# Kernel tuning notes

Hardware: AMD Instinct MI355X
Metric: run time of the kernel (lower is better)

Reference implementation:

```python
"""Two-layer hybrid decoder trunk (YOCO-style dual path).

Layer 0 (mixer A): macaron half-step SwiGLU -> HGRN2 gated linear recurrence with
state expansion (chunkwise form, learned lower-bounded forget gate, output gate)
-> macaron half-step SwiGLU.
After the last A layer, one shared K/V (RMS-normed, QK-normed keys, partial
rotary) is produced from the residual stream.
Layer 1 (mixer B): macaron half-step SwiGLU -> sliding-window (128) grouped-query
attention with learned per-head sinks, reading the shared K/V, computed in banded
128-query blocks -> macaron half-step SwiGLU.

Input x: (BATCH, SEQ, D_MODEL) float32. Output: (BATCH, SEQ, D_MODEL).
"""
import jax, jax.numpy as jnp
from jax import lax

D_MODEL = 1024
BATCH = 16
SEQ = 2048
DEPTH = 2

N_A_LAYERS = DEPTH // 2
N_B_LAYERS = DEPTH - N_A_LAYERS

D_FF = 2816
MACARON_WEIGHT = 0.5

HG_HEADS = 8
HG_DK = 128
HG_FD = HG_HEADS * HG_DK
HG_DV = D_MODEL // HG_HEADS
HG_CHUNK = 64

ATT_HEADS = 16
ATT_KV_HEADS = 2
ATT_GROUP = ATT_HEADS // ATT_KV_HEADS
ATT_HEAD_DIM = 64
WINDOW = 128
ATT_SCALE = ATT_HEAD_DIM ** -0.5

ROPE_THETA = 500000.0
ROT_DIM = ATT_HEAD_DIM // 4

EPS = 1e-6


def rms_norm(x, g):
    xf = x.astype(jnp.float32)
    y = xf * lax.rsqrt(jnp.mean(xf * xf, axis=-1, keepdims=True) + EPS)
    return (y * g.astype(jnp.float32)).astype(x.dtype)


def swiglu(h, w_gate_up, w_down):
    gate, up = jnp.split(h @ w_gate_up, 2, axis=-1)
    return (jax.nn.silu(gate) * up) @ w_down


def partial_rope(x, pos):
    half = ROT_DIM // 2
    inv_freq = jnp.power(ROPE_THETA, -jnp.arange(half, dtype=jnp.float32) * (2.0 / ROT_DIM))
    ang = pos.astype(jnp.float32)[:, None] * inv_freq[None, :]
    cos = jnp.cos(ang)[None, :, None, :]
    sin = jnp.sin(ang)[None, :, None, :]
    xf = x.astype(jnp.float32)
    x1 = xf[..., :half]
    x2 = xf[..., half:ROT_DIM]
    out = jnp.concatenate([x1 * cos - x2 * sin, x2 * cos + x1 * sin, xf[..., ROT_DIM:]], axis=-1)
    return out.astype(x.dtype)


def hgrn2_mixer(h, w_in, lower_bound, onorm_g, w_out):
    B, S, _ = h.shape
    n_chunks = S // HG_CHUNK
    proj = h @ w_in
    q, f, i, g = jnp.split(proj, [HG_FD, 2 * HG_FD, 2 * HG_FD + D_MODEL], axis=-1)
    q = jax.nn.silu(q.astype(jnp.float32))
    forget = lower_bound + (1.0 - lower_bound) * jax.nn.sigmoid(f.astype(jnp.float32))
    k = 1.0 - forget
    log_f = jnp.log(forget)

    def to_chunks(t, d):
        return t.reshape(B, n_chunks, HG_CHUNK, HG_HEADS, d).transpose(1, 0, 3, 2, 4)

    qc = to_chunks(q, HG_DK)
    kc = to_chunks(k, HG_DK)
    vc = to_chunks(i.astype(jnp.float32), HG_DV)
    lc = to_chunks(log_f, HG_DK)
    causal = jnp.tril(jnp.ones((HG_CHUNK, HG_CHUNK), dtype=bool))

    def step(state, inp):
        q_t, k_t, v_t, l_t = inp
        b = jnp.cumsum(l_t, axis=-2)
        b_end = b[..., -1:, :]
        q_e = q_t * jnp.exp(b)
        k_e = k_t * jnp.exp(-b)
        k_d = k_t * jnp.exp(b_end - b)
        scores = jnp.einsum('bhtk,bhsk->bhts', q_e, k_e)
        scores = jnp.where(causal, scores, 0.0)
        o = (jnp.einsum('bhtk,bhkv->bhtv', q_e, state)
             + jnp.einsum('bhts,bhsv->bhtv', scores, v_t))
        new_state = (jnp.exp(b_end)[..., 0, :, None] * state
                     + jnp.einsum('bhsk,bhsv->bhkv', k_d, v_t))
        return new_state, o

    state0 = jnp.zeros((B, HG_HEADS, HG_DK, HG_DV), dtype=jnp.float32)
    _, o = lax.scan(step, state0, (qc, kc, vc, lc))
    o = o.transpose(1, 0, 3, 2, 4).reshape(B, S, HG_HEADS, HG_DV)
    gate = jax.nn.silu(g.astype(jnp.float32)).reshape(B, S, HG_HEADS, HG_DV)
    o = rms_norm(o, onorm_g) * gate
    return o.reshape(B, S, D_MODEL).astype(h.dtype) @ w_out


def shared_kv(h, kv_norm_g, kv_w, k_norm_g, pos):
    B, S, _ = h.shape
    hn = rms_norm(h, kv_norm_g)
    k, v = jnp.split(hn @ kv_w, 2, axis=-1)
    k = k.reshape(B, S, ATT_KV_HEADS, ATT_HEAD_DIM)
    k = partial_rope(rms_norm(k, k_norm_g), pos)
    v = v.reshape(B, S, ATT_KV_HEADS, ATT_HEAD_DIM)
    return k, v


def swa_sink_mixer(h, k, v, w_q, q_norm_g, sinks, w_out, pos):
    B, S, _ = h.shape
    n_blocks = S // WINDOW
    q = (h @ w_q).reshape(B, S, ATT_HEADS, ATT_HEAD_DIM)
    q = partial_rope(rms_norm(q, q_norm_g), pos)
    qb = q.reshape(B, n_blocks, WINDOW, ATT_KV_HEADS, ATT_GROUP, ATT_HEAD_DIM).astype(jnp.float32)
    kb = k.reshape(B, n_blocks, WINDOW, ATT_KV_HEADS, ATT_HEAD_DIM).astype(jnp.float32)
    vb = v.reshape(B, n_blocks, WINDOW, ATT_KV_HEADS, ATT_HEAD_DIM).astype(jnp.float32)
    pad = jnp.zeros_like(kb[:, :1])
    k_band = jnp.concatenate([jnp.concatenate([pad, kb[:, :-1]], axis=1), kb], axis=2)
    v_band = jnp.concatenate([jnp.concatenate([pad, vb[:, :-1]], axis=1), vb], axis=2)
    scores = jnp.einsum('bnqkgd,bnskd->bnkgqs', qb, k_band) * ATT_SCALE
    q_pos = jnp.arange(S).reshape(n_blocks, WINDOW)[:, :, None]
    k_pos = (jnp.arange(n_blocks)[:, None] * WINDOW - WINDOW + jnp.arange(2 * WINDOW)[None, :])[:, None, :]
    delta = q_pos - k_pos
    allowed = (delta >= 0) & (delta < WINDOW) & (k_pos >= 0)
    scores = jnp.where(allowed[None, :, None, None], scores, -jnp.inf)
    sink = jnp.broadcast_to(
        sinks.astype(jnp.float32).reshape(ATT_KV_HEADS, ATT_GROUP)[None, None, :, :, None, None],
        scores.shape[:-1] + (1,))
    probs = jax.nn.softmax(jnp.concatenate([scores, sink], axis=-1), axis=-1)[..., :-1]
    o = jnp.einsum('bnkgqs,bnskd->bnqkgd', probs, v_band)
    o = o.reshape(B, S, ATT_HEADS * ATT_HEAD_DIM).astype(h.dtype)
    return o @ w_out


def setup_inputs(seed: int = 0) -> dict:
    key = jax.random.key(seed)
    ks = jax.random.split(key, 16)
    f32 = jnp.float32

    def w(k, shape, fan_in):
        return jax.random.normal(k, shape, f32) * (fan_in ** -0.5)

    def gain(k, shape):
        return 1.0 + 0.01 * jax.random.normal(k, shape, f32)

    return {
        "x": jax.random.normal(ks[0], (BATCH, SEQ, D_MODEL), f32),
        "ffn_norm_g": gain(ks[1], (DEPTH, 2, D_MODEL)),
        "ffn_w_gate_up": w(ks[2], (DEPTH, 2, D_MODEL, 2 * D_FF), D_MODEL),
        "ffn_w_down": w(ks[3], (DEPTH, 2, D_FF, D_MODEL), D_FF),
        "mix_norm_g": gain(ks[4], (DEPTH, D_MODEL)),
        "hgrn_w_in": w(ks[5], (N_A_LAYERS, D_MODEL, 2 * HG_FD + 2 * D_MODEL), D_MODEL),
        "hgrn_lb_logits": 0.1 * jax.random.normal(ks[6], (N_A_LAYERS + 1, HG_FD), f32),
        "hgrn_onorm_g": gain(ks[7], (N_A_LAYERS, HG_DV)),
        "hgrn_w_out": w(ks[8], (N_A_LAYERS, D_MODEL, D_MODEL), D_MODEL),
        "kv_norm_g": gain(ks[9], (D_MODEL,)),
        "kv_w": w(ks[10], (D_MODEL, 2 * ATT_KV_HEADS * ATT_HEAD_DIM), D_MODEL),
        "k_norm_g": gain(ks[11], (ATT_HEAD_DIM,)),
        "attn_w_q": w(ks[12], (N_B_LAYERS, D_MODEL, ATT_HEADS * ATT_HEAD_DIM), D_MODEL),
        "q_norm_g": gain(ks[13], (N_B_LAYERS, ATT_HEAD_DIM)),
        "attn_sinks": jax.random.normal(ks[14], (N_B_LAYERS, ATT_HEADS), f32),
        "attn_w_out": w(ks[15], (N_B_LAYERS, ATT_HEADS * ATT_HEAD_DIM, D_MODEL), ATT_HEADS * ATT_HEAD_DIM),
    }


def reference(x, ffn_norm_g, ffn_w_gate_up, ffn_w_down, mix_norm_g, hgrn_w_in, hgrn_lb_logits,
              hgrn_onorm_g, hgrn_w_out, kv_norm_g, kv_w, k_norm_g, attn_w_q, q_norm_g,
              attn_sinks, attn_w_out):
    pos = jnp.arange(x.shape[1])
    lower_bounds = jnp.cumsum(jax.nn.softmax(hgrn_lb_logits.astype(jnp.float32), axis=0), axis=0)
    h = x
    k_sh = None
    v_sh = None
    for layer in range(DEPTH):
        h = h + MACARON_WEIGHT * swiglu(rms_norm(h, ffn_norm_g[layer, 0]),
                                        ffn_w_gate_up[layer, 0], ffn_w_down[layer, 0])
        hn = rms_norm(h, mix_norm_g[layer])
        if layer < N_A_LAYERS:
            a = layer
            h = h + hgrn2_mixer(hn, hgrn_w_in[a], lower_bounds[a], hgrn_onorm_g[a], hgrn_w_out[a])
        else:
            b = layer - N_A_LAYERS
            h = h + swa_sink_mixer(hn, k_sh, v_sh, attn_w_q[b], q_norm_g[b], attn_sinks[b],
                                   attn_w_out[b], pos)
        h = h + MACARON_WEIGHT * swiglu(rms_norm(h, ffn_norm_g[layer, 1]),
                                        ffn_w_gate_up[layer, 1], ffn_w_down[layer, 1])
        if layer == N_A_LAYERS - 1:
            k_sh, v_sh = shared_kv(h, kv_norm_g, kv_w, k_norm_g, pos)
    return h
```

## Files before the change

### kernel.hip

```cpp
#include <hip/hip_runtime.h>
#include <hip/hip_cooperative_groups.h>
#include <cstdio>
#include <cstdint>
namespace cg = cooperative_groups;
namespace pg8 {
#define PG8_LAS __attribute__((address_space(3)))
typedef unsigned short bf16_t;
typedef short bf16x8 __attribute__((ext_vector_type(8)));
typedef float f32x4 __attribute__((ext_vector_type(4)));
typedef unsigned u32x4 __attribute__((ext_vector_type(4)));
constexpr int BM = 256, BK = 64, HALF = 128, HTB = HALF * BK * 2  , STAGE_BYTES = 8 * HTB, NXCD = 8, WGM = 4;

__host__ __device__ __forceinline__ int lds_byte(int r, int c) { const int st = (r >> 4) * 2 + (c >> 5), rr = r & 15, cc = c & 31, ob = rr * 64 + cc * 2; return st * 1024 + (ob ^ (((ob >> 9) & 1) << 5)); }
__host__ __device__ __forceinline__ void stage_rc(int b, int& R, int& C) { const int st = b / 1024, sb = b % 1024, swz = sb ^ (((sb >> 9) & 1) << 5); R = (st >> 1) * 16 + swz / 64; C = (st & 1) * 32 + (swz % 64) / 2; }
__host__ __device__ __forceinline__ int perm32(int rho) { const int n = rho >> 4, i = rho & 15; return 8 * (i >> 2) + 4 * n + (i & 3); }

struct Unit { int pm, pn; };
struct Gemm { const bf16_t* A; const bf16_t* Bt; int M, N, K; };

struct StaticOrder {
    int nM, nN, nwg, G, c;
    __host__ __device__ void init(int M, int N, int G_, int c_) { nM = M / BM; nN = N / BM; nwg = nM * nN; G = G_; c = c_; }
    __host__ __device__ bool next(int i, Unit& u) const {
        const long L = (long)i * G + c; if (L >= nwg) return false;
// ... 255 lines not shown
    bf16x8 At[4][2], B0[2][2], B1[2][2];
    const char* cA = (const char*)g.A + (size_t)cur.pm * tstep; const char* cB = (const char*)g.Bt + (size_t)cur.pn * tstep;
    S.a_ready(cur);
    if constexpr (SP2) {
        PG8_STAGE(PG8_SB(0, 0), cB, voffB); PG8_STAGE(PG8_SB(0, 1), cB + hstep, voffB); PG8_STAGE(PG8_SA(0, 0), cA, voffA); PG8_STAGE(PG8_SA(0, 1), cA + hstep, voffA);
        if (wr == 1) PG8_BAR;
        PG8_WAIT_V(2); PG8_BAR;
        PG8_STAGE(PG8_SB(1, 0), cB + kstep, voffB); PG8_STAGE(PG8_SA(1, 0), cA + kstep, voffA); PG8_STAGE(PG8_SB(1, 1), cB + hstep + kstep, voffB);
        PG8_WAIT_V(6); PG8_BAR;
    } else {
        PG8_STAGE(PG8_SB(0, 0), cB, voffB); PG8_STAGE(PG8_SA(0, 0), cA, voffA); PG8_STAGE(PG8_SB(0, 1), cB + hstep, voffB); PG8_STAGE(PG8_SA(0, 1), cA + hstep, voffA);
        if (wr == 1) PG8_BAR;
        PG8_WAIT_V(4); PG8_BAR;
        PG8_STAGE(PG8_SB(1, 0), cB + kstep, voffB); PG8_STAGE(PG8_SA(1, 0), cA + kstep, voffA); PG8_STAGE(PG8_SB(1, 1), cB + hstep + kstep, voffB);
        PG8_WAIT_V(6); PG8_BAR;
    }
    for (;;) {
        const bool has_next = S.next(ui + 1, nxt);
        const char* nA = has_next ? (const char*)g.A + (size_t)nxt.pm * tstep : cA; const char* nB = has_next ? (const char*)g.Bt + (size_t)nxt.pn * tstep : cB;
        for (int t = 0; t < nt; t += 2) {
            const bool last = (t == nt - 2);
            const char* a1 = cA + (size_t)(t + 1) * kstep;
            const char* a2 = last ? nA : cA + (size_t)(t + 2) * kstep; const char* b2 = last ? nB : cB + (size_t)(t + 2) * kstep;
            const char* a3 = a2 + kstep; const char* b3 = b2 + kstep;
            if (last && has_next) S.a_ready(nxt);
            if constexpr (SP2) {
            PG8_LDB(B0, 0, 0); PG8_LDB(B1, 0, 1); PG8_SCHED; PG8_LDA(At, 0, 0); PG8_STAGE(PG8_SA(1, 1), a1 + hstep, voffA);
            PG8_WAIT_V(8); PG8_WAIT_L(0); PG8_BAR; PG8_MMA(0, 0, At, B0); PG8_MMA(0, 1, At, B1); PG8_BAR; PG8_SCHED;
            PG8_LDA(At, 0, 1); PG8_STAGE(PG8_SB(0, 0), b2, voffB); PG8_STAGE(PG8_SB(0, 1), b2 + hstep, voffB); PG8_STAGE(PG8_SA(0, 0), a2, voffA);
            PG8_WAIT_V(8); PG8_WAIT_L(0); PG8_BAR; PG8_MMA(1, 0, At, B0); PG8_MMA(1, 1, At, B1); PG8_BAR; PG8_SCHED;
            PG8_LDB(B0, 1, 0); PG8_LDB(B1, 1, 1); PG8_SCHED; PG8_LDA(At, 1, 0); PG8_STAGE(PG8_SA(0, 1), a2 + hstep, voffA);
            PG8_WAIT_V(8); PG8_WAIT_L(0); PG8_BAR; PG8_MMA(0, 0, At, B0); PG8_MMA(0, 1, At, B1); PG8_BAR; PG8_SCHED;
            PG8_LDA(At, 1, 1); PG8_STAGE(PG8_SB(1, 0), b3, voffB); PG8_STAGE(PG8_SB(1, 1), b3 + hstep, voffB); PG8_STAGE(PG8_SA(1, 0), a3, voffA);
            PG8_WAIT_V(8); PG8_WAIT_L(0); PG8_BAR; PG8_MMA(1, 0, At, B0); PG8_MMA(1, 1, At, B1); PG8_BAR; PG8_SCHED;
            } else {
            PG8_LDB(B0, 0, 0); PG8_SCHED; PG8_LDA(At, 0, 0); PG8_STAGE(PG8_SA(1, 1), a1 + hstep, voffA);
            PG8_WAIT_L(8); PG8_BAR; PG8_WAIT_L(0); PG8_MMA(0, 0, At, B0); PG8_BAR; PG8_SCHED;
            PG8_LDB(B1, 0, 1); PG8_STAGE(PG8_SB(0, 0), b2, voffB);
            PG8_BAR; PG8_WAIT_L(0); PG8_MMA(0, 1, At, B1); PG8_BAR;
            PG8_LDA(At, 0, 1); PG8_STAGE(PG8_SA(0, 0), a2, voffA);
            PG8_BAR; PG8_WAIT_L(0); PG8_MMA(1, 0, At, B0); PG8_BAR; PG8_SCHED;
            PG8_STAGE(PG8_SB(0, 1), b2 + hstep, voffB);
            PG8_WAIT_V(6); PG8_BAR; PG8_MMA(1, 1, At, B1); PG8_BAR;
            PG8_LDB(B0, 1, 0); PG8_SCHED; PG8_LDA(At, 1, 0); PG8_STAGE(PG8_SA(0, 1), a2 + hstep, voffA);
            PG8_WAIT_L(8); PG8_BAR; PG8_WAIT_L(0); PG8_MMA(0, 0, At, B0); PG8_BAR; PG8_SCHED;
            PG8_LDB(B1, 1, 1); PG8_STAGE(PG8_SB(1, 0), b3, voffB);
            PG8_BAR; PG8_WAIT_L(0); PG8_MMA(0, 1, At, B1); PG8_BAR;
            PG8_LDA(At, 1, 1); PG8_STAGE(PG8_SA(1, 0), a3, voffA);
            PG8_BAR; PG8_WAIT_L(0); PG8_MMA(1, 0, At, B0); PG8_BAR; PG8_SCHED;
            PG8_STAGE(PG8_SB(1, 1), b3 + hstep, voffB);
            PG8_WAIT_V(6); PG8_BAR; PG8_MMA(1, 1, At, B1); PG8_BAR;
            }
        }
        if constexpr (ALIGN_EPI) { if (wr == 0) PG8_BAR; }
        if constexpr (!Epi::AFTER_DRAIN) { E(acc, cur, wr, wc, fr, fq); S.done(cur); }
        if (!has_next) break;
#pragma unroll
        for (int a = 0; a < 2; ++a)
#pragma unroll
            for (int b = 0; b < 2; ++b)
#pragma unroll
                for (int m = 0; m < 4; ++m)
#pragma unroll
                    for (int n = 0; n < 2; ++n) acc[a][b][m][n] = (f32x4){0.f, 0.f, 0.f, 0.f};
        cur = nxt; cA = nA; cB = nB; ++ui;
        if constexpr (ALIGN_EPI) { if (wr == 1) PG8_BAR; }
    }
    PG8_WAIT_V(0);
    if constexpr (!ALIGN_EPI) { if (wr == 0) PG8_BAR; }
    PG8_BAR;
    if constexpr (Epi::AFTER_DRAIN) { E.fused(acc, cur, wr, wc, fr, fq, lds, wid, lane); S.done(cur); }
#undef PG8_SA
#undef PG8_SB
#undef PG8_STAGE
#undef PG8_LDA
#undef PG8_LDB
#undef PG8_MMA
#undef PG8_WAIT_V
#undef PG8_WAIT_L
#undef PG8_BAR
#undef PG8_SCHED
}
}
#define LAS __attribute__((address_space(3)))
#define XB_TMO      128
#define XB_XCNT(j)  (256  + 64 * (j))
#define XB_XSUB(j)  (1280 + 64 * (j))
#define XB_XGEN(j)  (2304 + 64 * (j))
#define XB_TOP      3328
#define XB_TOPGEN   3392
#define XCD_BAR_WORDS 3456
#define XB_SPIN_CAP (1u << 18)

__device__ __forceinline__ unsigned xb_ld(unsigned* p)              { return __hip_atomic_load(p, __ATOMIC_RELAXED, __HIP_MEMORY_SCOPE_AGENT); }
__device__ __forceinline__ unsigned xb_add(unsigned* p, unsigned v) { return __hip_atomic_fetch_add(p, v, __ATOMIC_RELAXED, __HIP_MEMORY_SCOPE_AGENT); }
__device__ __forceinline__ unsigned xb_xcc_id() { return (unsigned)__builtin_amdgcn_s_getreg((3 << 11) | 20) & 0xFu; }
#define XB_SPIN(cond, bar) do { unsigned _sp = 0; while (cond) { __builtin_amdgcn_s_sleep(1); \
    if ((++_sp & 255u) == 0u) { if (xb_ld(&(bar)[XB_TMO])) break; if (_sp > XB_SPIN_CAP) { atomicAdd(&(bar)[XB_TMO], 1u); break; } } } } while (0)

struct XcdBarrier {
    unsigned* bar; unsigned x;
    volatile LAS unsigned* st;
};

__device__ __forceinline__ XcdBarrier xcd_barrier_post(unsigned* bar, volatile LAS unsigned* st) {
    XcdBarrier b; b.bar = bar; b.x = xb_xcc_id(); b.st = st;
    if (threadIdx.x == 0) (void)xb_add(&bar[XB_XCNT(b.x)], 1u);
    return b;
}
__device__ __forceinline__ void xcd_barrier_complete(unsigned* bar, unsigned x, unsigned& nloc, unsigned& nx) {
    const unsigned G = gridDim.x * gridDim.y * gridDim.z;
    unsigned sum, cnt, mine, sp = 0u;
    for (;;) {
        sum = 0u; cnt = 0u; mine = 0u;
#pragma unroll
        for (unsigned j = 0; j < 16; ++j) { const unsigned c = xb_ld(&bar[XB_XCNT(j)]); sum += c; cnt += (c > 0u) ? 1u : 0u; mine = (j == x) ? c : mine; }
        if (sum == G) break;
        __builtin_amdgcn_s_sleep(1);
        if ((++sp & 255u) == 0u) { if (xb_ld(&bar[XB_TMO])) break; if (sp > XB_SPIN_CAP) { atomicAdd(&bar[XB_TMO], 1u); break; } }
    }
    nloc = mine > 0u ? mine : 1u; nx = cnt > 0u ? cnt : 1u;
}

__device__ __forceinline__ void xcd_barrier(const XcdBarrier& b) {
    asm volatile("s_waitcnt vmcnt(0)" ::: "memory");
    __syncthreads();
    if (threadIdx.x == 0) {
        unsigned* bar = b.bar;
        __builtin_amdgcn_s_waitcnt(0);
        unsigned nloc = b.st[0], nx = b.st[1];
        if (nloc == 0u) { xcd_barrier_complete(bar, b.x, nloc, nx); b.st[0] = nloc; b.st[1] = nx; }
        const unsigned old = xb_add(&bar[XB_XSUB(b.x)], 1u);
        const unsigned gen = old / nloc;
        if (old + 1u == (gen + 1u) * nloc) {
            __builtin_amdgcn_fence(__ATOMIC_RELEASE, "agent");
            asm volatile("s_waitcnt vmcnt(0)" ::: "memory");
            const unsigned og = xb_add(&bar[XB_TOP], 1u);
            const unsigned tg = og / nx;
            if (og + 1u == (tg + 1u) * nx) xb_add(&bar[XB_TOPGEN], 1u);
            else XB_SPIN(xb_ld(&bar[XB_TOPGEN]) == tg, bar);
            __builtin_amdgcn_fence(__ATOMIC_ACQUIRE, "agent");
            xb_add(&bar[XB_XGEN(b.x)], 1u);
            asm volatile("s_waitcnt vmcnt(0)" ::: "memory");
        } else {
            XB_SPIN(xb_ld(&bar[XB_XGEN(b.x)]) == gen, bar);
            __builtin_amdgcn_fence(__ATOMIC_ACQUIRE, "agent");
            asm volatile("s_waitcnt vmcnt(0)" ::: "memory");
        }
    }
    __syncthreads();
}

#define XL_CNT(j)  (3584 + 64 * (j))
__device__ __forceinline__ void xcd_local_barrier(unsigned* bar, unsigned x, unsigned nloc) {
    asm volatile("s_waitcnt vmcnt(0)" ::: "memory");
    __syncthreads();
    if (threadIdx.x == 0) {
        __builtin_amdgcn_s_waitcnt(0);
        const unsigned old = xb_add(&bar[XL_CNT(x)], 1u);
        const unsigned target = (old / nloc + 1u) * nloc;
        XB_SPIN(xb_ld(&bar[XL_CNT(x)]) < target, bar);
        __builtin_amdgcn_fence(__ATOMIC_ACQUIRE, "agent");
        asm volatile("s_waitcnt vmcnt(0)" ::: "memory");
    }
    __syncthreads();
}

constexpr int NWAVES = 8;
constexpr int BATCH = 16, SEQ = 2048, D = 1024, FF = 2816, M = BATCH * SEQ;
constexpr int HG_HEADS = 8, HG_DK = 128, HG_CHUNK = 64, NCHUNK = SEQ / HG_CHUNK;
constexpr int ATT_HEADS = 16, ATT_KVH = 2, ATT_HD = 64, WINDOW = 128, NBLK = SEQ / WINDOW;
constexpr float EPS = 1e-6f;

#ifndef PROBE_DUP
#define PROBE_DUP 0
#endif
#ifndef MK_ONE_LAUNCH
#define MK_ONE_LAUNCH 1
#endif

constexpr size_t MiB = 1u << 20;
constexpr size_t SZ_WGU = (size_t)2 * FF * D * 2, SZ_WD = (size_t)D * FF * 2;
constexpr size_t WS_MISC = 0;
constexpr size_t WS_BAR = 512 * 1024, BAR_BYTES = 16384;
constexpr size_t WS_WGU = 1 * MiB;
constexpr size_t WS_WD = WS_WGU + 4 * SZ_WGU;
constexpr size_t WS_WIN = WS_WD + 4 * SZ_WD;
constexpr size_t WS_WHO = WS_WIN + (size_t)4096 * D * 2;
constexpr size_t WS_WKV = WS_WHO + (size_t)D * D * 2;
constexpr size_t WS_WQ = WS_WKV + (size_t)256 * D * 2;
constexpr size_t WS_WAO = WS_WQ + (size_t)D * D * 2;
constexpr size_t WS_WEND = WS_WAO + (size_t)D * D * 2;
constexpr size_t WS_HB = 88 * MiB;
constexpr size_t WS_SSQ = WS_HB + 64 * MiB;
constexpr size_t WS_KB = WS_SSQ + 2 * MiB;
constexpr size_t WS_VB = WS_KB + 8 * MiB;
constexpr size_t WS_R = WS_VB + 8 * MiB;
constexpr size_t WS_ACT = WS_R;
constexpr size_t WS_HQ = WS_R, WS_HLOGF = WS_R + 64 * MiB, WS_HV = WS_R + 192 * MiB, WS_HG = WS_R + 256 * MiB;
constexpr size_t WS_QA = WS_R + 192 * MiB;
constexpr size_t WS_END = WS_R + 320 * MiB;
static_assert(WS_WEND <= WS_HB && (size_t)M * FF * 2 <= 320 * MiB && WS_END <= 512 * MiB, "d_ws map");

constexpr int LDS_BYTES = 147456;

typedef unsigned short bf16;
typedef unsigned v4u __attribute__((ext_vector_type(4)));
typedef unsigned v2u __attribute__((ext_vector_type(2)));
typedef float f32x4 __attribute__((ext_vector_type(4)));
typedef float f32x16 __attribute__((ext_vector_type(16)));
typedef short bf16x8 __attribute__((ext_vector_type(8)));
#define LDS_WAIT() asm volatile("s_waitcnt lgkmcnt(0)" ::: "memory")
__device__ __forceinline__ unsigned f2bf(float f) { unsigned u = __builtin_bit_cast(unsigned, f); return (u + 0x7fffu + ((u >> 16) & 1u)) >> 16; }
__device__ __forceinline__ unsigned pk2(float lo, float hi) { return pg8::cvt_pk_bf16(lo, hi); }
__device__ __forceinline__ float bf2f(unsigned short b) { return __builtin_bit_cast(float, (unsigned)b << 16); }
__device__ __forceinline__ float wave_sum(float v) {
#pragma unroll
    for (int o = 1; o < 64; o <<= 1) v += __shfl_xor(v, o);
    return v;
}

template <int MODE> __device__ __forceinline__ int remap_row(int n) {
    if (MODE == 1) { const int bj = n >= FF ? 1 : 0, r = n - bj * FF, t = r >> 7, j = r & 127; return 256 * t + 128 * bj + j; }
    if (MODE == 2) { const int head = n >> 6, d = n & 63, pn = head >> 2, wc = head & 3, bj = d >> 5, j = d & 31; return 256 * pn + 128 * bj + 32 * wc + j; }
    return n;
}
struct Args {
    const float* x; const float* ffn_norm_g; const float* ffn_w_gate_up; const float* ffn_w_down; const float* mix_norm_g; const float* hgrn_w_in; const float* hgrn_lb_logits;
    const float* hgrn_onorm_g; const float* hgrn_w_out; const float* kv_norm_g; const float* kv_w; const float* k_norm_g; const float* attn_w_q; const float* q_norm_g;
    const float* attn_sinks; const float* attn_w_out;
    float* out; unsigned char* ws; int ph_lo, ph_hi;
};

struct TItem { const float* W; const float* gk; bf16* WT; int K, N, mode, k0, n0; };
__device__ __forceinline__ int remap_rt(int mode, int n) { return mode == 1 ? remap_row<1>(n) : (mode == 2 ? remap_row<2>(n) : n); }
template <int SET> __device__ __forceinline__ TItem titem(const Args& a, int it) {
    unsigned char* ws = a.ws; TItem t; int r = it;
    constexpr int I_GU = (D / 64) * (2 * FF / 32), I_D = (FF / 64) * (D / 32), I_IN = (D / 64) * (4096 / 32), I_SQ = (D / 64) * (D / 32), I_KV = (D / 64) * (256 / 32);
    if (SET == 0) {
        if (r < I_GU) { t.W = a.ffn_w_gate_up; t.gk = a.ffn_norm_g; t.WT = (bf16*)(ws + WS_WGU); t.K = D; t.N = 2 * FF; t.mode = 1; }
        else if ((r -= I_GU) < I_D) { t.W = a.ffn_w_down; t.gk = nullptr; t.WT = (bf16*)(ws + WS_WD); t.K = FF; t.N = D; t.mode = 0; }
        else if ((r -= I_D) < I_IN) { t.W = a.hgrn_w_in; t.gk = a.mix_norm_g; t.WT = (bf16*)(ws + WS_WIN); t.K = D; t.N = 4096; t.mode = 0; }
        else { r -= I_IN; t.W = a.hgrn_w_out; t.gk = nullptr; t.WT = (bf16*)(ws + WS_WHO); t.K = D; t.N = D; t.mode = 0; }
    } else {
        if (r < 3 * I_GU) { const int l = 1 + r / I_GU; r -= (l - 1) * I_GU; t.W = a.ffn_w_gate_up + (size_t)l * D * 2 * FF; t.gk = a.ffn_norm_g + l * D; t.WT = (bf16*)(ws + WS_WGU + l * SZ_WGU); t.K = D; t.N = 2 * FF; t.mode = 1; }
        else if ((r -= 3 * I_GU) < 3 * I_D) { const int l = 1 + r / I_D; r -= (l - 1) * I_D; t.W = a.ffn_w_down + (size_t)l * FF * D; t.gk = nullptr; t.WT = (bf16*)(ws + WS_WD + l * SZ_WD); t.K = FF; t.N = D; t.mode = 0; }
        else if ((r -= 3 * I_D) < I_KV) { t.W = a.kv_w; t.gk = a.kv_norm_g; t.WT = (bf16*)(ws + WS_WKV); t.K = D; t.N = 256; t.mode = 2; }
        else if ((r -= I_KV) < I_SQ) { t.W = a.attn_w_q; t.gk = a.mix_norm_g + D; t.WT = (bf16*)(ws + WS_WQ); t.K = D; t.N = D; t.mode = 2; }
        else { r -= I_SQ; t.W = a.attn_w_out; t.gk = nullptr; t.WT = (bf16*)(ws + WS_WAO); t.K = D; t.N = D; t.mode = 0; }
    }
    const int nblk = t.N / 32, kb = r / nblk, nb = r - kb * nblk; t.k0 = 64 * kb; t.n0 = 32 * nb;
    return t;
}
struct TRegs { float r[32]; f32x4 g0, g1; };
__device__ __forceinline__ void tload(const TItem& t, int lane, TRegs& q) {
    const float* p = t.W + (size_t)(t.k0 + (lane >> 5)) * t.N + t.n0 + (lane & 31);
#pragma unroll
    for (int i = 0; i < 32; ++i) q.r[i] = p[(size_t)(2 * i) * t.N];
    if (t.gk) { q.g0 = *(const f32x4*)(t.gk + t.k0 + 8 * (lane & 7)); q.g1 = *(const f32x4*)(t.gk + t.k0 + 8 * (lane & 7) + 4); }
    else { q.g0 = (f32x4){1.f, 1.f, 1.f, 1.f}; q.g1 = q.g0; }
}
__device__ __forceinline__ void tfinish(const TItem& t, LAS float* scr, int lane, const TRegs& q) {
#pragma unroll
    for (int i = 0; i < 32; ++i) scr[(2 * i + (lane >> 5)) * 33 + (lane & 31)] = q.r[i];
    LDS_WAIT(); asm volatile("" ::: "memory");
    const int c = lane & 7;
#pragma unroll
    for (int j = 0; j < 4; ++j) { const int n = (lane >> 3) + 8 * j; const LAS float* s = scr + (8 * c) * 33 + n;
        v4u o; o.x = pk2(s[0 * 33] * q.g0[0], s[1 * 33] * q.g0[1]); o.y = pk2(s[2 * 33] * q.g0[2], s[3 * 33] * q.g0[3]); o.z = pk2(s[4 * 33] * q.g1[0], s[5 * 33] * q.g1[1]); o.w = pk2(s[6 * 33] * q.g1[2], s[7 * 33] * q.g1[3]);
        *(v4u*)(t.WT + (size_t)remap_rt(t.mode, t.n0 + n) * t.K + t.k0 + 8 * c) = o; }
    LDS_WAIT(); asm volatile("" ::: "memory");
}
template <int SET> __device__ __forceinline__ void p0_transposes(const Args& a, LAS unsigned char* lds, int widx, int nw, int wave, int lane) {
    LAS float* scr = (LAS float*)(lds + wave * 16384);
    const int gw = widx * NWAVES + wave, NGW = nw * NWAVES;
    constexpr int I_GU = (D / 64) * (2 * FF / 32), I_D = (FF / 64) * (D / 32), I_IN = (D / 64) * (4096 / 32), I_SQ = (D / 64) * (D / 32), I_KV = (D / 64) * (256 / 32);
    constexpr int NITEMS = SET == 0 ? I_GU + I_D + I_IN + I_SQ : 3 * I_GU + 3 * I_D + 2 * I_SQ + I_KV;
    int it = gw; if (it >= NITEMS) return;
    TItem ta = titem<SET>(a, it), tb = ta; TRegs ra, rb;
    tload(ta, lane, ra);
    for (;;) {
        const int i1 = it + NGW; const bool h1 = i1 < NITEMS;
        if (h1) { tb = titem<SET>(a, i1); tload(tb, lane, rb); }
        tfinish(ta, scr, lane, ra);
        if (!h1) break;
        const int i2 = i1 + NGW; const bool h2 = i2 < NITEMS;
        if (h2) { ta = titem<SET>(a, i2); tload(ta, lane, ra); }
        tfinish(tb, scr, lane, rb);
        if (!h2) break;
        it = i2;
    }
}
__device__ __forceinline__ void p0_prologue(const Args& a, LAS unsigned char* lds, int bid, int G, int wave, int lane) {
    p0_transposes<0>(a, lds, bid, G, wave, lane);
    const int gw = bid * NWAVES + wave, NGW = G * NWAVES;
    unsigned char* ws = a.ws;
    bf16* hb = (bf16*)(ws + WS_HB); float* ssq = (float*)(ws + WS_SSQ);
    for (int m = gw; m < M; m += 2 * NGW) {
        const int m2 = m + NGW;
        const bool has2 = m2 < M;
        const f32x4* xr = (const f32x4*)(a.x + (size_t)m * D) + lane; const f32x4* xr2 = (const f32x4*)(a.x + (size_t)(has2 ? m2 : m) * D) + lane;
        f32x4 v[4], v2[4]; float s = 0.f, s2 = 0.f;
#pragma unroll
        for (int j = 0; j < 4; ++j) { v[j] = xr[64 * j]; v2[j] = xr2[64 * j]; }
#pragma unroll
        for (int j = 0; j < 4; ++j) { s += (v[j].x * v[j].x + v[j].y * v[j].y) + (v[j].z * v[j].z + v[j].w * v[j].w); s2 += (v2[j].x * v2[j].x + v2[j].y * v2[j].y) + (v2[j].z * v2[j].z + v2[j].w * v2[j].w); }
        s = wave_sum(s); s2 = wave_sum(s2);
        unsigned long long* o8 = (unsigned long long*)(hb + (size_t)m * D) + lane;
#pragma unroll
        for (int j = 0; j < 4; ++j) o8[64 * j] = (unsigned long long)pk2(v[j].x, v[j].y) | ((unsigned long long)pk2(v[j].z, v[j].w) << 32);
        if (lane < 16) ssq[(size_t)m * 16 + lane] = lane == 0 ? s : 0.f;
        if (has2) {
            unsigned long long* o82 = (unsigned long long*)(hb + (size_t)m2 * D) + lane;
#pragma unroll
            for (int j = 0; j < 4; ++j) o82[64 * j] = (unsigned long long)pk2(v2[j].x, v2[j].y) | ((unsigned long long)pk2(v2[j].z, v2[j].w) << 32);
            if (lane < 16) ssq[(size_t)m2 * 16 + lane] = lane == 0 ? s2 : 0.f;
        }
// ... 112 lines not shown
                    }
            }
            __builtin_amdgcn_sched_barrier(0);
            bf16x8 vf[2];
            {
                bf16x8 kf[8][2]; f32x4 dec[8];
#pragma unroll
                for (int ks = 0; ks < 2; ++ks) vf[ks] = *(const LAS bf16x8*)(lds + HVT + (16 * w + lr) * PT + (32 * ks + 8 * g) * 2);
#pragma unroll
                for (int j = 0; j < 8; ++j) { dec[j] = *(const LAS f32x4*)(lds + HBEND + (16 * j + 4 * g) * 4);
#pragma unroll
                    for (int ks = 0; ks < 2; ++ks) kf[j][ks] = *(const LAS bf16x8*)(lds + HKDT + (16 * j + lr) * PT + (32 * ks + 8 * g) * 2); }
                __builtin_amdgcn_sched_barrier(0);
#pragma unroll
                for (int j = 0; j < 8; ++j) S[j] = S[j] * dec[j];
#pragma unroll
                for (int ks = 0; ks < 2; ++ks)
#pragma unroll
                    for (int j = 0; j < 8; ++j) S[j] = __builtin_amdgcn_mfma_f32_16x16x32_bf16(kf[j][ks], vf[ks], S[j], 0, 0, 0);
            }
            __builtin_amdgcn_sched_barrier(0);
            LDS_WAIT(); __builtin_amdgcn_s_barrier(); asm volatile("" ::: "memory");
            {
                bf16x8 scf[4][2];
#pragma unroll
                for (int t4 = 0; t4 < 4; ++t4)
#pragma unroll
                    for (int ks = 0; ks < 2; ++ks) if (2 * ks <= t4) scf[t4][ks] = *(const LAS bf16x8*)(lds + HSC + (16 * t4 + lr) * PT + (32 * ks + 8 * g) * 2);
                __builtin_amdgcn_sched_barrier(0);
#pragma unroll
                for (int ks = 0; ks < 2; ++ks)
#pragma unroll
                    for (int t4 = 0; t4 < 4; ++t4) if (2 * ks <= t4) o[t4] = __builtin_amdgcn_mfma_f32_16x16x32_bf16(vf[ks], scf[t4][ks], o[t4], 0, 0, 0);
            }
#pragma unroll
            for (int t4 = 0; t4 < 4; ++t4) { float ss = (o[t4][0] * o[t4][0] + o[t4][1] * o[t4][1]) + (o[t4][2] * o[t4][2] + o[t4][3] * o[t4][3]); ss += __shfl_xor(ss, 16); ss += __shfl_xor(ss, 32);
                if (g == 0) *(LAS float*)(lds + HNRM + ((16 * t4 + lr) * 8 + w) * 4) = ss; }
        }
        LDS_WAIT(); __builtin_amdgcn_s_barrier(); asm volatile("" ::: "memory");
        HG_FINALIZE(rbase + (NCHUNK - 1) * HG_CHUNK);
    }
#undef HG_FINALIZE
}

constexpr int AKB = 0, APK = 144, AVT = 36864, APV = 528;
__device__ __forceinline__ void attn_phase(LAS unsigned char* lds, const bf16* qa, const bf16* kb, const bf16* vb, bf16* ao, const float* sinks, int G, int bid, int iend, int tid, int w, int lane) {
    const int h = lane >> 5, tl = lane & 31;
    for (int item = bid; item < iend; item += G) {
        const int b = item >> 5, blk = (item >> 1) & 15, kvh = item & 1;
        __syncthreads();
        { const int r = tid >> 1, hf = tid & 1;
          const int d = tid >> 3, seg = tid & 7;
          v4u kx[4], vx[4];
          const bool lo_ok = blk > 0 || r >= 128;
          if (lo_ok) { const size_t grow = (size_t)b * SEQ + (blk - 1) * WINDOW + r; const v4u* kp = (const v4u*)(kb + grow * 128 + kvh * 64 + hf * 32);
#pragma unroll
              for (int i = 0; i < 4; ++i) kx[i] = kp[i]; }
#pragma unroll
          for (int pb = 0; pb < 2; ++pb) if (blk > 0 || pb == 1) { const v4u* vp = (const v4u*)(vb + ((((size_t)b * NBLK + (blk - 1 + pb)) * ATT_KVH + kvh) * 64 + d) * 128 + seg * 16); vx[2 * pb] = vp[0]; vx[2 * pb + 1] = vp[1]; }
          if (lo_ok) {
#pragma unroll
              for (int i = 0; i < 4; ++i) *(LAS v4u*)(lds + AKB + r * APK + (hf * 32 + 8 * i) * 2) = kx[i]; }
#pragma unroll
          for (int pb = 0; pb < 2; ++pb) if (blk > 0 || pb == 1) { *(LAS v4u*)(lds + AVT + d * APV + (pb * 128 + seg * 16) * 2) = vx[2 * pb]; *(LAS v4u*)(lds + AVT + d * APV + (pb * 128 + seg * 16 + 8) * 2) = vx[2 * pb + 1]; }
        }
        __syncthreads();
        const int head = kvh * 8 + w; const float sink = sinks[head] * 1.4426950408889634f;
        bf16x8 qn[4];
        { const size_t qrow0 = (size_t)b * SEQ + blk * WINDOW + tl;
#pragma unroll
          for (int kk = 0; kk < 4; ++kk) qn[kk] = *(const bf16x8*)(qa + qrow0 * 1024 + head * 64 + 16 * kk + 8 * h); }
#pragma unroll 1
        for (int tq = 0; tq < 4; ++tq) {
            const size_t qrow = (size_t)b * SEQ + blk * WINDOW + 32 * tq + tl;
            bf16x8 qf[4];
#pragma unroll
            for (int kk = 0; kk < 4; ++kk) qf[kk] = qn[kk];
            if (tq < 3) {
#pragma unroll
                for (int kk = 0; kk < 4; ++kk) qn[kk] = *(const bf16x8*)(qa + (qrow + 32) * 1024 + head * 64 + 16 * kk + 8 * h);
            }
            const int jlo = blk == 0 ? 4 : 0;
            f32x16 S[5];
            bf16x8 kfr[2][4];
#pragma unroll
            for (int kk = 0; kk < 4; ++kk) kfr[0][kk] = *(const LAS bf16x8*)(lds + AKB + (32 * tq + tl) * APK + (16 * kk + 8 * h) * 2);
#pragma unroll
            for (int jj = 0; jj < 5; ++jj) {
                if (jj < 4) {
#pragma unroll
                    for (int kk = 0; kk < 4; ++kk) kfr[(jj + 1) & 1][kk] = *(const LAS bf16x8*)(lds + AKB + (32 * (tq + jj + 1) + tl) * APK + (16 * kk + 8 * h) * 2);
                }
                __builtin_amdgcn_sched_barrier(0);
#pragma unroll
                for (int e = 0; e < 16; ++e) S[jj][e] = 0.f;
#pragma unroll
                for (int kk = 0; kk < 4; ++kk) S[jj] = __builtin_amdgcn_mfma_f32_32x32x16_bf16(kfr[jj & 1][kk], qf[kk], S[jj], 0, 0, 0);
                __builtin_amdgcn_sched_barrier(0);
            }
#pragma unroll
            for (int e = 0; e < 16; ++e) { const int sl = (e & 3) + 8 * (e >> 2) + 4 * h; S[0][e] = (sl > tl) ? S[0][e] : -INFINITY; S[4][e] = (sl <= tl) ? S[4][e] : -INFINITY; }
            if (blk == 0) {
#pragma unroll
                for (int jj = 0; jj < 4; ++jj) if (tq + jj < 4) {
#pragma unroll
                    for (int e = 0; e < 16; ++e) S[jj][e] = -INFINITY; }
            }
            float mx = sink;
#pragma unroll
            for (int jj = 0; jj < 5; ++jj)
#pragma unroll
                for (int e = 0; e < 16; e += 2) mx = fmaxf(mx, fmaxf(S[jj][e], S[jj][e + 1]));
            mx = fmaxf(mx, __shfl_xor(mx, 32));
            float sum = 0.f;
#pragma unroll
            for (int jj = 0; jj < 5; ++jj)
#pragma unroll
                for (int e = 0; e < 16; ++e) { S[jj][e] = __builtin_amdgcn_exp2f(S[jj][e] - mx); sum += S[jj][e]; }
            sum += __shfl_xor(sum, 32); sum += __builtin_amdgcn_exp2f(sink - mx);
            const float inv = 1.0f / sum;
            f32x16 O[2];
#pragma unroll
            for (int dt = 0; dt < 2; ++dt)
#pragma unroll
                for (int e = 0; e < 16; ++e) O[dt][e] = 0.f;
            v2u vfr[2][2][2];
#define AT_VLOAD(buf, st) do { const int j_ = tq + ((st) >> 1), a_ = (st) & 1; _Pragma("unroll") for (int dt = 0; dt < 2; ++dt) { \
                vfr[buf][dt][0] = *(const LAS v2u*)(lds + AVT + (32 * dt + tl) * APV + (32 * j_ + 16 * a_ + 4 * h) * 2); vfr[buf][dt][1] = *(const LAS v2u*)(lds + AVT + (32 * dt + tl) * APV + (32 * j_ + 16 * a_ + 8 + 4 * h) * 2); } } while (0)
            AT_VLOAD(0, 0);
#pragma unroll
            for (int st = 0; st < 10; ++st) {
                const int jj = st >> 1, a2 = st & 1;
                if (st < 9) AT_VLOAD((st + 1) & 1, st + 1);
                __builtin_amdgcn_sched_barrier(0);
                if (tq + jj >= jlo) {
                    v4u pp; pp.x = pk2(S[jj][8 * a2 + 0], S[jj][8 * a2 + 1]); pp.y = pk2(S[jj][8 * a2 + 2], S[jj][8 * a2 + 3]); pp.z = pk2(S[jj][8 * a2 + 4], S[jj][8 * a2 + 5]); pp.w = pk2(S[jj][8 * a2 + 6], S[jj][8 * a2 + 7]);
                    const bf16x8 pf = __builtin_bit_cast(bf16x8, pp);
#pragma unroll
                    for (int dt = 0; dt < 2; ++dt) { v4u v4; v4.x = vfr[st & 1][dt][0].x; v4.y = vfr[st & 1][dt][0].y; v4.z = vfr[st & 1][dt][1].x; v4.w = vfr[st & 1][dt][1].y;
                        O[dt] = __builtin_amdgcn_mfma_f32_32x32x16_bf16(__builtin_bit_cast(bf16x8, v4), pf, O[dt], 0, 0, 0); }
                }
                __builtin_amdgcn_sched_barrier(0);
            }
#undef AT_VLOAD
#pragma unroll
            for (int dt = 0; dt < 2; ++dt)
#pragma unroll
                for (int rg = 0; rg < 4; ++rg) { v2u ov; ov.x = pk2(O[dt][4 * rg] * inv, O[dt][4 * rg + 1] * inv); ov.y = pk2(O[dt][4 * rg + 2] * inv, O[dt][4 * rg + 3] * inv);
                    *(v2u*)(ao + qrow * 1024 + head * 64 + 32 * dt + 8 * rg + 4 * h) = ov; }
        }
    }
}

struct ListOrder {
    int pm0, pn0, pm1, pn1, n;
    __device__ __forceinline__ bool next(int i, pg8::Unit& u) const { if (i >= n) return false; u.pm = i == 0 ? pm0 : pm1; u.pn = i == 0 ? pn0 : pn1; return true; }
    __device__ __forceinline__ void a_ready(const pg8::Unit&) const {}
    __device__ __forceinline__ void done(const pg8::Unit&) const {}
};
constexpr int N_PHASES = 15;
__global__ void __launch_bounds__(NWAVES * 64, 2) yoco_fwd(Args args) {
    extern __shared__ __attribute__((aligned(16))) unsigned char lds_raw[];
    LAS unsigned char* lds = (LAS unsigned char*)lds_raw;
    const int tid = threadIdx.x, lane = tid & 63, wave = __builtin_amdgcn_readfirstlane(tid >> 6);
    const int G = gridDim.x, bid = blockIdx.x;
    unsigned char* ws = args.ws;
    bf16* hb = (bf16*)(ws + WS_HB); float* ssq = (float*)(ws + WS_SSQ); bf16* act = (bf16*)(ws + WS_ACT);
    const float* lbv = (const float*)(ws + WS_MISC); const float* rope = (const float*)(ws + WS_MISC + 65536);
    const int lo = args.ph_lo, hi = args.ph_hi;
    volatile LAS unsigned* bst = (volatile LAS unsigned*)(lds + 131072 + 64);
    if (tid < 4) bst[tid] = 0u;
    __syncthreads();
    XcdBarrier bar; bar.bar = (unsigned*)(ws + WS_BAR); bar.x = 0; bar.st = bst;
    if (hi - lo > 1) { bar.x = xb_xcc_id(); if (tid == 0) bst[2] = xb_add(&bar.bar[XB_XCNT(bar.x)], 1u); }
    __syncthreads();
    const int xcc = (int)bar.x, xrank = (int)bst[2];
    int xl = 0, vc = bid;
#define IN(k) (lo <= (k) && (k) < hi)
    if (lo < 0) cg::this_grid().sync();
#define SEAM(k) do { if (IN(k) && IN((k) + 1)) { if (xl && (k) != 0 && (k) != 2 && (k) != 4) xcd_local_barrier(bar.bar, bar.x, 32u); else xcd_barrier(bar); if (PROBE_DUP == 3) xcd_barrier(bar); } } while (0)
    typedef pg8::StaticOrder SO;
#define GEMM_PHASE(EPI, Aptr, Bptr, NN, KK, Eobj) do { pg8::Gemm g_{(const pg8::bf16_t*)(Aptr), (const pg8::bf16_t*)(Bptr), M, (NN), (KK)}; SO S_; S_.init(M, (NN), G, vc); \
        pg8::gemm_phase<EPI, SO, true, true>(lds, g_, S_, Eobj); } while (0)

    if (IN(0)) { if (PROBE_DUP == 1) { p0_prologue(args, lds, bid, G, wave, lane); __syncthreads(); } p0_prologue(args, lds, bid, G, wave, lane); } SEAM(0);
    if (lo == 0 && hi == N_PHASES) {
        if (tid == 0) { unsigned ok = (G == 256) ? 1u : 0u;
            for (unsigned j = 0; j < 16; ++j) { const unsigned cnt = xb_ld(&bar.bar[XB_XCNT(j)]); if (cnt != (j < 8u ? 32u : 0u)) ok = 0u; }
            bst[3] = ok; }
        __syncthreads();
        xl = (int)bst[3];
        if (xl) vc = xrank * 8 + xcc;
    }
    if (IN(1)) { pg8::EpiSwiGLU E{act, ssq}; GEMM_PHASE(pg8::EpiSwiGLU, hb, ws + WS_WGU + 0 * SZ_WGU, 2 * FF, D, E); if (PROBE_DUP == 6) { __syncthreads(); GEMM_PHASE(pg8::EpiSwiGLU, hb, ws + WS_WGU + 0 * SZ_WGU, 2 * FF, D, E); } } SEAM(1);
    if (IN(2)) { if (PROBE_DUP == 7) { pg8::EpiResid<false> E0{(bf16*)(ws + WS_R + 176 * MiB), (float*)(ws + WS_R + 240 * MiB), args.out, 0.5f}; GEMM_PHASE(pg8::EpiResid<false>, act, ws + WS_WD + 0 * SZ_WD, D, FF, E0); __syncthreads(); }
                 pg8::EpiResid<false> E{hb, ssq, args.out, 0.5f}; GEMM_PHASE(pg8::EpiResid<false>, act, ws + WS_WD + 0 * SZ_WD, D, FF, E); } SEAM(2);
    if (IN(3)) { pg8::EpiHgrnIn E{(bf16*)(ws + WS_HQ), (float*)(ws + WS_HLOGF), (long)((WS_HV - WS_HQ) / 2), (long)((WS_HG - WS_HQ) / 2), lbv, ssq}; GEMM_PHASE(pg8::EpiHgrnIn, hb, ws + WS_WIN, 4096, D, E); if (PROBE_DUP == 9) { __syncthreads(); GEMM_PHASE(pg8::EpiHgrnIn, hb, ws + WS_WIN, 4096, D, E); } } SEAM(3);
    if (IN(4)) { if (PROBE_DUP == 2) { hgrn_phase(lds, (const bf16*)(ws + WS_HQ), (const float*)(ws + WS_HLOGF), (const bf16*)(ws + WS_HV), (const bf16*)(ws + WS_HG), (bf16*)(ws + WS_KB), args.hgrn_onorm_g, G, bid, tid, wave, lane); __syncthreads(); }
                 hgrn_phase(lds, (const bf16*)(ws + WS_HQ), (const float*)(ws + WS_HLOGF), (const bf16*)(ws + WS_HV), (const bf16*)(ws + WS_HG), (bf16*)(ws + WS_HG), args.hgrn_onorm_g, xl ? BATCH * HG_HEADS : G, xl ? (xrank < 16 ? (2 * xcc + (xrank >> 3)) * 8 + (xrank & 7) : BATCH * HG_HEADS) : bid, tid, wave, lane, bar.bar, bar.x, xl ? 17 : -1);
                 __syncthreads();
                 if (xl) { if (xrank >= 16) {
                         p0_transposes<1>(args, lds, (xrank - 16) * 8 + xcc, 128, wave, lane);
                         xcd_local_barrier(bar.bar, bar.x, 32u);
                         __syncthreads();
                         const int e0 = xrank - 16, e1 = e0 + 16; const int pl0 = e0 >> 2, pl1 = e1 >> 2;
                         ListOrder LS{16 * xcc + (pl0 < 4 ? pl0 : pl0 + 4), e0 & 3, 16 * xcc + (pl1 < 4 ? pl1 : pl1 + 4), e1 & 3, 2};
                         pg8::Gemm g_{(const pg8::bf16_t*)(ws + WS_HG), (const pg8::bf16_t*)(ws + WS_WHO), M, D, D}; pg8::EpiResid<false> E5{hb, ssq, args.out, 1.0f};
                         pg8::gemm_phase<pg8::EpiResid<false>, ListOrder, true, true>(lds, g_, LS, E5); } }
                 else if (G > BATCH * HG_HEADS) { if (bid >= BATCH * HG_HEADS) p0_transposes<1>(args, lds, bid - BATCH * HG_HEADS, G - BATCH * HG_HEADS, wave, lane); } else p0_transposes<1>(args, lds, bid, G, wave, lane); } SEAM(4);
    if (IN(5)) { pg8::EpiResid<false> E{hb, ssq, args.out, 1.0f};
                 if (xl) { const int pl = xrank >> 2;
                     ListOrder LS{16 * xcc + 4 + (pl < 4 ? pl : pl + 4), xrank & 3, 0, 0, 1};
                     pg8::Gemm g_{(const pg8::bf16_t*)(ws + WS_HG), (const pg8::bf16_t*)(ws + WS_WHO), M, D, D};
                     pg8::gemm_phase<pg8::EpiResid<false>, ListOrder, true, true>(lds, g_, LS, E); }
                 else GEMM_PHASE(pg8::EpiResid<false>, ws + WS_HG, ws + WS_WHO, D, D, E); } SEAM(5);
    if (IN(6)) { pg8::EpiSwiGLU E{act, ssq}; GEMM_PHASE(pg8::EpiSwiGLU, hb, ws + WS_WGU + 1 * SZ_WGU, 2 * FF, D, E); } SEAM(6);
    if (IN(7)) { pg8::EpiResid<false> E{hb, ssq, args.out, 0.5f}; GEMM_PHASE(pg8::EpiResid<false>, act, ws + WS_WD + 1 * SZ_WD, D, FF, E); } SEAM(7);
    if (IN(8)) { pg8::EpiHead<false> E{(bf16*)(ws + WS_KB), (long)((WS_VB - WS_KB) / 2), args.k_norm_g, rope, ssq, 1.0f}; GEMM_PHASE(pg8::EpiHead<false>, hb, ws + WS_WKV, 256, D, E); if (PROBE_DUP == 8) { __syncthreads(); GEMM_PHASE(pg8::EpiHead<false>, hb, ws + WS_WKV, 256, D, E); }
                 __syncthreads();
                 pg8::EpiSwiGLU E2{act, ssq}; GEMM_PHASE(pg8::EpiSwiGLU, hb, ws + WS_WGU + 2 * SZ_WGU, 2 * FF, D, E2); } SEAM(8);
    if (IN(9)) { pg8::EpiResid<false> E{hb, ssq, args.out, 0.5f}; GEMM_PHASE(pg8::EpiResid<false>, act, ws + WS_WD + 2 * SZ_WD, D, FF, E); } SEAM(9);
    if (IN(10)) { pg8::EpiHead<true> E{(bf16*)(ws + WS_QA), 0l, args.q_norm_g, rope, ssq, 0.125f * 1.4426950408889634f}; GEMM_PHASE(pg8::EpiHead<true>, hb, ws + WS_WQ, D, D, E); } SEAM(10);
    if (IN(11)) { if (PROBE_DUP == 4) { attn_phase(lds, (const bf16*)(ws + WS_QA), (const bf16*)(ws + WS_KB), (const bf16*)(ws + WS_VB), (bf16*)(ws + WS_R + 128 * MiB), args.attn_sinks, G, bid, BATCH * NBLK * ATT_KVH, tid, wave, lane); __syncthreads(); }
                  attn_phase(lds, (const bf16*)(ws + WS_QA), (const bf16*)(ws + WS_KB), (const bf16*)(ws + WS_VB), (bf16*)(ws + WS_QA), args.attn_sinks, xl ? 32 : G, xl ? 64 * xcc + xrank : bid, xl ? 64 * xcc + 64 : BATCH * NBLK * ATT_KVH, tid, wave, lane); } SEAM(11);
    if (IN(12)) { if (PROBE_DUP == 10) { pg8::EpiResid<false> E0{(bf16*)(ws + WS_R + 176 * MiB), (float*)(ws + WS_R + 240 * MiB), args.out, 1.0f}; GEMM_PHASE(pg8::EpiResid<false>, ws + WS_QA, ws + WS_WAO, D, D, E0); __syncthreads(); }
                  pg8::EpiResid<false> E{hb, ssq, args.out, 1.0f}; GEMM_PHASE(pg8::EpiResid<false>, ws + WS_QA, ws + WS_WAO, D, D, E); } SEAM(12);
    if (IN(13)) { pg8::EpiSwiGLU E{act, ssq}; GEMM_PHASE(pg8::EpiSwiGLU, hb, ws + WS_WGU + 3 * SZ_WGU, 2 * FF, D, E); } SEAM(13);
    if (IN(14)) { pg8::EpiResid<true> E{hb, ssq, args.out, 0.5f}; GEMM_PHASE(pg8::EpiResid<true>, act, ws + WS_WD + 3 * SZ_WD, D, FF, E); }
#undef IN
#undef SEAM
#undef GEMM_PHASE
}

extern "C" void kernel_launch(void* const* d_in, const int* in_sizes, int n_in, void* d_out, int out_size, void* d_ws, size_t ws_size, hipStream_t stream) {
    static int grid = 0;
    if (grid == 0) {
        if (n_in != 16 || in_sizes[0] != M * D || out_size != M * D || ws_size < WS_END) { fprintf(stderr, "kernel_launch: unexpected problem (n_in %d, in0 %d, out %d, ws %zu, need %zu)\n", n_in, n_in > 0 ? in_sizes[0] : -1, out_size, ws_size, (size_t)WS_END); grid = -1; return; }
        int dev = 0, cus = 0, per_cu = 0;
        if (hipGetDevice(&dev) != hipSuccess || hipDeviceGetAttribute(&cus, hipDeviceAttributeMultiprocessorCount, dev) != hipSuccess) { grid = -1; return; }
        if (hipFuncSetAttribute((const void*)yoco_fwd, hipFuncAttributeMaxDynamicSharedMemorySize, LDS_BYTES) != hipSuccess) { fprintf(stderr, "kernel_launch: hipFuncSetAttribute failed\n"); grid = -1; return; }
        if (hipOccupancyMaxActiveBlocksPerMultiprocessor(&per_cu, (const void*)yoco_fwd, NWAVES * 64, LDS_BYTES) != hipSuccess || per_cu < 1) { fprintf(stderr, "kernel_launch: occupancy query says %d\n", per_cu); per_cu = 1; }
        (void)hipGetLastError();
        grid = cus;
    }
    if (grid < 0) return;
    Args a{};
    a.x = (const float*)d_in[0]; a.ffn_norm_g = (const float*)d_in[1]; a.ffn_w_gate_up = (const float*)d_in[2]; a.ffn_w_down = (const float*)d_in[3]; a.mix_norm_g = (const float*)d_in[4];
    a.hgrn_w_in = (const float*)d_in[5]; a.hgrn_lb_logits = (const float*)d_in[6]; a.hgrn_onorm_g = (const float*)d_in[7]; a.hgrn_w_out = (const float*)d_in[8]; a.kv_norm_g = (const float*)d_in[9];
    a.kv_w = (const float*)d_in[10]; a.k_norm_g = (const float*)d_in[11]; a.attn_w_q = (const float*)d_in[12]; a.q_norm_g = (const float*)d_in[13]; a.attn_sinks = (const float*)d_in[14]; a.attn_w_out = (const float*)d_in[15];
    a.out = (float*)d_out; a.ws = (unsigned char*)d_ws;
#if MK_ONE_LAUNCH
    if (hipMemsetAsync((char*)d_ws + WS_BAR, 0, BAR_BYTES, stream) != hipSuccess) { fprintf(stderr, "kernel_launch: memset failed\n"); return; }
    a.ph_lo = 0; a.ph_hi = N_PHASES;
    void* kargs[] = {&a};
    hipError_t e = hipLaunchCooperativeKernel((const void*)yoco_fwd, dim3(grid), dim3(NWAVES * 64), kargs, LDS_BYTES, stream);
    if (e != hipSuccess) fprintf(stderr, "kernel_launch: cooperative launch failed: %s (grid %d)\n", hipGetErrorString(e), grid);
#else
    for (int p = 0; p < N_PHASES; ++p) { a.ph_lo = p; a.ph_hi = p + 1; hipLaunchKernelGGL(yoco_fwd, dim3(grid), dim3(NWAVES * 64), LDS_BYTES, stream, a); }
#endif
}
```

Before: 2.708 ms.

## Overlap HGRN out-projection with next SwiGLU GEMM via per-XCD dependency counters

In the XCD-local mode, this removes the grid-wide seam between the HGRN output projection (phase 5) and the following SwiGLU gate/up GEMM (phase 6). Blocks that finish their out-projection tiles bump a per-XCD counter. The other blocks start on gate/up tiles whose rows are already final and only wait on the counter before the remaining late rows. This replaces a full barrier with a finer dependency and keeps more blocks busy across the boundary. The cost is extra hand-written scheduling with fixed per-XCD unit counts, plus correctness risk if the row-split assumptions fail.

```diff
diff --git a/kernel.hip b/kernel.hip
--- a/kernel.hip
+++ b/kernel.hip
@@ -431,6 +431,7 @@
 }
 
 #define XL_CNT(j)  (3584 + 64 * (j))
+#define XL_DEP(j)  (3584 + 64 * (j) + 32)
 __device__ __forceinline__ void xcd_local_barrier(unsigned* bar, unsigned x, unsigned nloc) {
     asm volatile("s_waitcnt vmcnt(0)" ::: "memory");
     __syncthreads();
@@ -442,6 +443,17 @@
         __builtin_amdgcn_fence(__ATOMIC_ACQUIRE, "agent");
         asm volatile("s_waitcnt vmcnt(0)" ::: "memory");
     }
+    __syncthreads();
+}
+
+__device__ __forceinline__ void xl_signal(unsigned* word) {
+    asm volatile("s_waitcnt vmcnt(0)" ::: "memory");
+    __syncthreads();
+    if (threadIdx.x == 0) { __builtin_amdgcn_s_waitcnt(0); (void)xb_add(word, 1u); }
+}
+__device__ __forceinline__ void xl_wait(unsigned* word, unsigned want, unsigned* bar) {
+    __syncthreads();
+    if (threadIdx.x == 0) { XB_SPIN(xb_ld(word) < want, bar); __builtin_amdgcn_fence(__ATOMIC_ACQUIRE, "agent"); asm volatile("s_waitcnt vmcnt(0)" ::: "memory"); }
     __syncthreads();
 }
 
@@ -860,6 +872,13 @@
     }
 }
 
+struct GuList {
+    int x, base, stride, n, late;
+    __device__ __forceinline__ bool next(int i, pg8::Unit& u) const { if (i >= n) return false; const int U = base + stride * i, grp = U / 88, r = U - grp * 88, pml = grp * 4 + (r & 3);
+        u.pm = 16 * x + (late ? 4 : 0) + (pml < 4 ? pml : pml + 4); u.pn = r >> 2; return true; }
+    __device__ __forceinline__ void a_ready(const pg8::Unit&) const {}
+    __device__ __forceinline__ void done(const pg8::Unit&) const {}
+};
 struct ListOrder {
     int pm0, pn0, pm1, pn1, n;
     __device__ __forceinline__ bool next(int i, pg8::Unit& u) const { if (i >= n) return false; u.pm = i == 0 ? pm0 : pm1; u.pn = i == 0 ? pn0 : pn1; return true; }
@@ -916,13 +935,31 @@
                          pg8::Gemm g_{(const pg8::bf16_t*)(ws + WS_HG), (const pg8::bf16_t*)(ws + WS_WHO), M, D, D}; pg8::EpiResid<false> E5{hb, ssq, args.out, 1.0f};
                          pg8::gemm_phase<pg8::EpiResid<false>, ListOrder, true, true>(lds, g_, LS, E5); } }
                  else if (G > BATCH * HG_HEADS) { if (bid >= BATCH * HG_HEADS) p0_transposes<1>(args, lds, bid - BATCH * HG_HEADS, G - BATCH * HG_HEADS, wave, lane); } else p0_transposes<1>(args, lds, bid, G, wave, lane); } SEAM(4);
-    if (IN(5)) { pg8::EpiResid<false> E{hb, ssq, args.out, 1.0f};
-                 if (xl) { const int pl = xrank >> 2;
-                     ListOrder LS{16 * xcc + 4 + (pl < 4 ? pl : pl + 4), xrank & 3, 0, 0, 1};
-                     pg8::Gemm g_{(const pg8::bf16_t*)(ws + WS_HG), (const pg8::bf16_t*)(ws + WS_WHO), M, D, D};
-                     pg8::gemm_phase<pg8::EpiResid<false>, ListOrder, true, true>(lds, g_, LS, E); }
-                 else GEMM_PHASE(pg8::EpiResid<false>, ws + WS_HG, ws + WS_WHO, D, D, E); } SEAM(5);
-    if (IN(6)) { pg8::EpiSwiGLU E{act, ssq}; GEMM_PHASE(pg8::EpiSwiGLU, hb, ws + WS_WGU + 1 * SZ_WGU, 2 * FF, D, E); } SEAM(6);
+    if (xl) {
+        pg8::EpiResid<false> E5{hb, ssq, args.out, 1.0f}; pg8::EpiSwiGLU E6{act, ssq};
+        pg8::Gemm g5{(const pg8::bf16_t*)(ws + WS_HG), (const pg8::bf16_t*)(ws + WS_WHO), M, D, D};
+        pg8::Gemm g6{(const pg8::bf16_t*)hb, (const pg8::bf16_t*)(ws + WS_WGU + 1 * SZ_WGU), M, 2 * FF, D};
+        unsigned* dep = bar.bar + XL_DEP(xcc);
+        if (xrank >= 16) {
+            const int e0 = xrank - 16, e1 = e0 + 16, pl0 = e0 >> 2, pl1 = e1 >> 2;
+            ListOrder LS{16 * xcc + 4 + (pl0 < 4 ? pl0 : pl0 + 4), e0 & 3, 16 * xcc + 4 + (pl1 < 4 ? pl1 : pl1 + 4), e1 & 3, 2};
+            pg8::gemm_phase<pg8::EpiResid<false>, ListOrder, true, true>(lds, g5, LS, E5);
+            xl_signal(dep);
+            xl_wait(dep, 16u, bar.bar);
+            GuList S6{xcc, xrank - 16, 16, 10, 1};
+            pg8::gemm_phase<pg8::EpiSwiGLU, GuList, true, true>(lds, g6, S6, E6);
+        } else {
+            GuList S6{xcc, xrank, 16, 11, 0};
+            pg8::gemm_phase<pg8::EpiSwiGLU, GuList, true, true>(lds, g6, S6, E6);
+            xl_wait(dep, 16u, bar.bar);
+            GuList S7{xcc, 160 + xrank, 16, 1, 1};
+            pg8::gemm_phase<pg8::EpiSwiGLU, GuList, true, true>(lds, g6, S7, E6);
+        }
+    } else {
+    if (IN(5)) { pg8::EpiResid<false> E{hb, ssq, args.out, 1.0f}; GEMM_PHASE(pg8::EpiResid<false>, ws + WS_HG, ws + WS_WHO, D, D, E); } SEAM(5);
+    if (IN(6)) { pg8::EpiSwiGLU E{act, ssq}; GEMM_PHASE(pg8::EpiSwiGLU, hb, ws + WS_WGU + 1 * SZ_WGU, 2 * FF, D, E); }
+    }
+    SEAM(6);
     if (IN(7)) { pg8::EpiResid<false> E{hb, ssq, args.out, 0.5f}; GEMM_PHASE(pg8::EpiResid<false>, act, ws + WS_WD + 1 * SZ_WD, D, FF, E); } SEAM(7);
     if (IN(8)) { pg8::EpiHead<false> E{(bf16*)(ws + WS_KB), (long)((WS_VB - WS_KB) / 2), args.k_norm_g, rope, ssq, 1.0f}; GEMM_PHASE(pg8::EpiHead<false>, hb, ws + WS_WKV, 256, D, E); if (PROBE_DUP == 8) { __syncthreads(); GEMM_PHASE(pg8::EpiHead<false>, hb, ws + WS_WKV, 256, D, E); }
                  __syncthreads();
```

Result: no change. 2.692 ms (-0.6%).
